# Performance work log

Measured on AMD Instinct MI355X. Metric: run time of the kernel, lower is better.

Reference implementation:

```python
"""Hybrid bidirectional encoder block with parallel head groups (Hymba-style).

One layer:
  h  = RMSNorm(x)
  z  = h @ W_in                       -> [q | k | v | u] column partition
  ya = 2-D neighbourhood attention(q, k, v)   (16 heads x 64, QK-norm, 2-D rel-pos bias)
  ys = bidirectional S5 (u)           (64 channel groups x 16, 64-dim complex state per group) + GELU + GLU
  x  = x + concat(RMSNorm(ya), RMSNorm(ys)) @ W_out
  x  = x + SwiGLU(RMSNorm(x))

Inputs: x [BATCH, SEQ, D_MODEL] float32 plus per-layer parameters stacked on a leading DEPTH axis.
Output: [BATCH, SEQ, D_MODEL].
"""
import math
import jax, jax.numpy as jnp
from jax import lax

D_MODEL = 2048
BATCH = 4
SEQ = 4096
DEPTH = 1

GRID_W = 64
WIN_H = 8
WIN_W = 16
ATTN_WIDTH = D_MODEL // 2
SSM_WIDTH = D_MODEL - ATTN_WIDTH
MIX_WIDTH = ATTN_WIDTH + SSM_WIDTH
HEAD_DIM = 64
N_HEADS = ATTN_WIDTH // HEAD_DIM
SSM_GROUP_CH = 16
SSM_GROUPS = SSM_WIDTH // SSM_GROUP_CH
SSM_STATE = 64
N_DIRS = 2
D_FF = ((8 * D_MODEL + 3 * 256 - 1) // (3 * 256)) * 256
IN_WIDTH = 3 * ATTN_WIDTH + SSM_WIDTH
RMS_EPS = 1e-6
NEG_INF = -1e30


def rmsnorm(x, g):
    xf = x.astype(jnp.float32)
    y = xf * lax.rsqrt(jnp.mean(xf * xf, axis=-1, keepdims=True) + RMS_EPS)
    return (y * g.astype(jnp.float32)).astype(x.dtype)


def neighbourhood_attention(q, k, v, q_gain, k_gain, rpb):
    """q,k,v: [B, S, H, Dh]; rpb: [H, 2*WIN_H-1, 2*WIN_W-1]. Returns [B, S, H*Dh]."""
    b, s, h, dh = q.shape
    rows = s // GRID_W
    kh = min(WIN_H, rows)
    q = rmsnorm(q, q_gain)
    k = rmsnorm(k, k_gain)
    qg = q.reshape(b, rows, GRID_W, h, dh)
    kg = k.reshape(b, rows, GRID_W, h, dh)
    vg = v.reshape(b, rows, GRID_W, h, dh)
    r_idx = jnp.arange(rows)
    row_start = jnp.clip(r_idx - kh // 2, 0, rows - kh)
    key_rows = row_start[:, None] + jnp.arange(kh)[None, :]
    k_blk = kg[:, key_rows]
    v_blk = vg[:, key_rows]
    c_idx = jnp.arange(GRID_W)
    col_start = jnp.clip(c_idx - WIN_W // 2, 0, GRID_W - WIN_W)
    col_in = (c_idx[None, :] >= col_start[:, None]) & (c_idx[None, :] < col_start[:, None] + WIN_W)
    dr_idx = key_rows - r_idx[:, None] + (WIN_H - 1)
    dc_idx = jnp.clip(c_idx[None, :] - c_idx[:, None], -(WIN_W - 1), WIN_W - 1) + (WIN_W - 1)
    bias = rpb[:, dr_idx[:, None, :, None], dc_idx[None, :, None, :]].astype(jnp.float32)
    scale = 1.0 / math.sqrt(dh)
    scores = jnp.einsum('brqhd,brikhd->bhrqik', qg, k_blk).astype(jnp.float32) * scale
    scores = jnp.where(col_in[None, None, None, :, None, :], scores + bias[None], NEG_INF)
    p = jax.nn.softmax(scores.reshape(b, h, rows, GRID_W, kh * GRID_W), axis=-1)
    p = p.reshape(b, h, rows, GRID_W, kh, GRID_W).astype(v.dtype)
    out = jnp.einsum('bhrqik,brikhd->brqhd', p, v_blk)
    return out.reshape(b, s, h * dh)


def _linear_recurrence(e1, e2):
    a1, b1 = e1
    a2, b2 = e2
    return a2 * a1, a2 * b1 + b2


def s5_bidirectional(u, a_re, a_im, b_re, b_im, c_re, c_im, log_step, d_skip, w_glu, b_glu):
    """u: [B, S, SSM_WIDTH]. a_*: [2, G, P]; b_*: [2, G, P, C]; c_*: [2, G, C, P];
    log_step: [2, G]; d_skip: [SSM_WIDTH]; w_glu: [SSM_WIDTH, SSM_WIDTH]; b_glu: [SSM_WIDTH]."""
    b, s, _ = u.shape
    ug = u.astype(jnp.float32).reshape(b, s, SSM_GROUPS, SSM_GROUP_CH)
    uc = lax.complex(ug, jnp.zeros_like(ug))
    y = jnp.zeros_like(ug)
    for d in range(N_DIRS):
        lam = lax.complex(jnp.minimum(a_re[d].astype(jnp.float32), -1e-4), a_im[d].astype(jnp.float32))
        dt = jnp.exp(log_step[d].astype(jnp.float32))[:, None]
        lam_bar = jnp.exp(lam * dt)
        b_mat = lax.complex(b_re[d].astype(jnp.float32), b_im[d].astype(jnp.float32))
        b_bar = ((lam_bar - 1.0) / lam)[:, :, None] * b_mat
        c_mat = lax.complex(c_re[d].astype(jnp.float32), c_im[d].astype(jnp.float32))
        bu = jnp.einsum('bsgc,gpc->bsgp', uc, b_bar)
        a_seq = jnp.broadcast_to(lam_bar[None, None], (1, s, SSM_GROUPS, SSM_STATE))
        _, states = lax.associative_scan(_linear_recurrence, (a_seq, bu), reverse=(d == 1), axis=1)
        y = y + jnp.real(jnp.einsum('bsgp,gcp->bsgc', states, c_mat))
    y = y.reshape(b, s, SSM_WIDTH) + d_skip.astype(jnp.float32) * ug.reshape(b, s, SSM_WIDTH)
    y = jax.nn.gelu(y.astype(u.dtype))
    return y * jax.nn.sigmoid(y @ w_glu + b_glu)


def setup_inputs(seed: int = 0) -> dict:
    key = jax.random.key(seed)
    ks = jax.random.split(key, 24)
    f32 = jnp.float32
    L, G, P, C = DEPTH, SSM_GROUPS, SSM_STATE, SSM_GROUP_CH
    nrm = lambda k, shp, sc: jax.random.normal(k, shp, f32) * sc
    a_im_base = jnp.pi * jnp.arange(P, dtype=f32)
    return {
        "x": jax.random.normal(ks[0], (BATCH, SEQ, D_MODEL), f32),
        "g_mix": 1.0 + nrm(ks[1], (L, D_MODEL), 0.05),
        "w_in": nrm(ks[2], (L, D_MODEL, IN_WIDTH), D_MODEL ** -0.5),
        "q_gain": 1.0 + nrm(ks[3], (L, HEAD_DIM), 0.05),
        "k_gain": 1.0 + nrm(ks[4], (L, HEAD_DIM), 0.05),
        "rpb": nrm(ks[5], (L, N_HEADS, 2 * WIN_H - 1, 2 * WIN_W - 1), 0.5),
        "ssm_a_re": -0.5 + nrm(ks[6], (L, N_DIRS, G, P), 0.01),
        "ssm_a_im": a_im_base + nrm(ks[7], (L, N_DIRS, G, P), 0.01),
        "ssm_b_re": nrm(ks[8], (L, N_DIRS, G, P, C), (2 * C) ** -0.5),
        "ssm_b_im": nrm(ks[9], (L, N_DIRS, G, P, C), (2 * C) ** -0.5),
        "ssm_c_re": nrm(ks[10], (L, N_DIRS, G, C, P), (2 * P) ** -0.5),
        "ssm_c_im": nrm(ks[11], (L, N_DIRS, G, C, P), (2 * P) ** -0.5),
        "ssm_log_step": jax.random.uniform(ks[12], (L, N_DIRS, G), f32, math.log(1e-3), math.log(1e-1)),
        "ssm_d": nrm(ks[13], (L, SSM_WIDTH), 1.0),
        "w_glu": nrm(ks[14], (L, SSM_WIDTH, SSM_WIDTH), SSM_WIDTH ** -0.5),
        "b_glu": nrm(ks[15], (L, SSM_WIDTH), 0.02),
        "g_out_attn": 1.0 + nrm(ks[16], (L, ATTN_WIDTH), 0.05),
        "g_out_ssm": 1.0 + nrm(ks[17], (L, SSM_WIDTH), 0.05),
        "w_out": nrm(ks[18], (L, MIX_WIDTH, D_MODEL), MIX_WIDTH ** -0.5),
        "g_ffn": 1.0 + nrm(ks[19], (L, D_MODEL), 0.05),
        "w_ffn_gate": nrm(ks[20], (L, D_MODEL, D_FF), D_MODEL ** -0.5),
        "w_ffn_up": nrm(ks[21], (L, D_MODEL, D_FF), D_MODEL ** -0.5),
        "w_ffn_down": nrm(ks[22], (L, D_FF, D_MODEL), D_FF ** -0.5),
    }


def reference(x, g_mix, w_in, q_gain, k_gain, rpb, ssm_a_re, ssm_a_im, ssm_b_re, ssm_b_im,
              ssm_c_re, ssm_c_im, ssm_log_step, ssm_d, w_glu, b_glu, g_out_attn, g_out_ssm,
              w_out, g_ffn, w_ffn_gate, w_ffn_up, w_ffn_down):
    b, s, _ = x.shape
    for l in range(DEPTH):
        h = rmsnorm(x, g_mix[l])
        z = h @ w_in[l]
        q, k, v, u = jnp.split(z, [ATTN_WIDTH, 2 * ATTN_WIDTH, 3 * ATTN_WIDTH], axis=-1)
        q = q.reshape(b, s, N_HEADS, HEAD_DIM)
        k = k.reshape(b, s, N_HEADS, HEAD_DIM)
        v = v.reshape(b, s, N_HEADS, HEAD_DIM)
        ya = neighbourhood_attention(q, k, v, q_gain[l], k_gain[l], rpb[l])
        ys = s5_bidirectional(u, ssm_a_re[l], ssm_a_im[l], ssm_b_re[l], ssm_b_im[l],
                              ssm_c_re[l], ssm_c_im[l], ssm_log_step[l], ssm_d[l],
                              w_glu[l], b_glu[l])
        y = jnp.concatenate([rmsnorm(ya, g_out_attn[l]), rmsnorm(ys, g_out_ssm[l])], axis=-1)
        x = x + y @ w_out[l]
        h = rmsnorm(x, g_ffn[l])
        x = x + (jax.nn.silu(h @ w_ffn_gate[l]) * (h @ w_ffn_up[l])) @ w_ffn_down[l]
    return x
```

## Files before the change

kernel.hip:

```cpp
#include <hip/hip_runtime.h>
#include <cstdio>
#include <cstdint>

#define DUP_PHASE (-1)
#ifndef MK_N_LAUNCHES
#define MK_N_LAUNCHES 1
#endif

#define GAS __attribute__((address_space(1)))
#define LAS __attribute__((address_space(3)))
typedef unsigned short bf16_t;
typedef short bf16x8 __attribute__((ext_vector_type(8)));
typedef short s16x4 __attribute__((ext_vector_type(4)));
typedef float f32x4 __attribute__((ext_vector_type(4)));
typedef float f32x2 __attribute__((ext_vector_type(2)));
typedef unsigned u32x4 __attribute__((ext_vector_type(4)));
typedef unsigned u32x2 __attribute__((ext_vector_type(2)));

constexpr int BATCH = 4, SEQ = 4096, DM = 2048, M = BATCH * SEQ;
constexpr int AW = 1024, SW = 1024, NH = 16, HD = 64, NQKV = 3 * AW, INW = 4096, DFF = 5632;
constexpr int GRIDW = 64, NROWS = SEQ / GRIDW;
constexpr int SG = 64, SC = 16, SP = 64;
constexpr int CL = 32, NCH = SEQ / CL, RCH = M / CL;
constexpr int KS5 = CL * SC + 256;
constexpr float RMS_EPS = 1e-6f;
constexpr int NPHASE = 7;

constexpr size_t MiB = 1u << 20;
constexpr size_t WS_CTL = 0, CTL_ZERO_BYTES = 262144;
constexpr size_t WS_WIN = 1 * MiB, WS_WGLU = 17 * MiB, WS_WOUT = 19 * MiB, WS_WGU = 27 * MiB, WS_WD = 71 * MiB;
constexpr size_t WS_WST = 93 * MiB, WS_KB = 109 * MiB, WS_WO = 111 * MiB, WS_LAML = 157 * MiB;
constexpr size_t WS_XN = 158 * MiB;
constexpr size_t WS_BIG = 222 * MiB;
constexpr size_t WS_A5 = WS_BIG + 96 * MiB, WS_E = WS_BIG + 144 * MiB;
constexpr size_t WS_YAYS = 398 * MiB, WS_SSQ = 462 * MiB, WS_YG = 464 * MiB, WS_END = 496 * MiB;
constexpr size_t WS_SSQA16 = WS_SSQ, WS_SSQA = WS_SSQ + 1 * MiB, WS_SSQS4 = WS_SSQA + 65536, WS_SSQX8 = WS_SSQS4 + 4 * 65536, WS_SSQ0 = WS_SSQX8 + 8 * 65536;
static_assert(WS_SSQ0 + 65536 <= WS_END, "ssq");
constexpr int CW_BAR = 4096;
constexpr int CW_GBAR = 8192;
static_assert((size_t)(CW_GBAR + 8 * 3456) * 4 <= CTL_ZERO_BYTES, "ctl");

constexpr int RING_BYTES = 131072;
constexpr int MISC_OFF = 143360;
constexpr int LDS_BYTES = 147456;

__device__ __forceinline__ unsigned cvt_pk_bf16(float lo, float hi) { unsigned r; asm volatile("v_cvt_pk_bf16_f32 %0, %1, %2" : "=v"(r) : "v"(lo), "v"(hi)); return r; }
__device__ __forceinline__ float bf_lo(unsigned w) { return __uint_as_float(w << 16); }
__device__ __forceinline__ float bf_hi(unsigned w) { return __uint_as_float(w & 0xffff0000u); }
__device__ __forceinline__ float fast_rcp(float x) { return __builtin_amdgcn_rcpf(x); }
__device__ __forceinline__ float fast_exp2(float x) { return __builtin_amdgcn_exp2f(x); }
__device__ __forceinline__ float sigmoidf_(float x) { return fast_rcp(1.0f + fast_exp2(-1.44269504089f * x)); }
__device__ __forceinline__ float gelu_tanh(float x) { const float t = x * (1.0f + 0.044715f * x * x); return x * fast_rcp(1.0f + fast_exp2(-2.30220818f * t)); }
__device__ __forceinline__ float wave_sum(float v) {
#pragma unroll
    for (int o = 1; o < 64; o <<= 1) v += __shfl_xor(v, o);
    return v;
}

namespace pg8 {
constexpr int BM = 256, BK = 64, HALF = 128, HTB = HALF * BK * 2, NXCD = 8, WGM = 8;
__host__ __device__ __forceinline__ int lds_byte(int r, int c) { const int st = (r >> 4) * 2 + (c >> 5), rr = r & 15, cc = c & 31, ob = rr * 64 + cc * 2; return st * 1024 + (ob ^ (((ob >> 9) & 1) << 5)); }
__host__ __device__ __forceinline__ void stage_rc(int b, int& R, int& C) { const int st = b / 1024, sb = b % 1024, swz = sb ^ (((sb >> 9) & 1) << 5); R = (st >> 1) * 16 + swz / 64; C = (st & 1) * 32 + (swz % 64) / 2; }
__host__ __device__ __forceinline__ int perm32(int rho) { const int n = rho >> 4, i = rho & 15; return 8 * (i >> 2) + 4 * n + (i & 3); }

struct Unit { int pm, pn, g, kh; };
struct Gemm { const bf16_t* A; const bf16_t* Bt; int lda, ldb, K; size_t sA, sB; const bf16_t* Bt2; };

struct StaticOrder {
    int nM, nN, nwg, G, c;
    __device__ void init(int M_, int N_, int G_, int c_) { nM = M_ / BM; nN = N_ / BM; nwg = nM * nN; G = G_; c = c_; }
    __device__ bool next(int i, Unit& u) const {
        const long L = (long)i * G + c; if (L >= nwg) return false;
        int wgid = (int)L; { const int q = nwg / NXCD, r = nwg % NXCD, xcd = wgid % NXCD, off = wgid / NXCD; wgid = (xcd < r ? xcd * (q + 1) : r * (q + 1) + (xcd - r) * q) + off; }
        const int nig = WGM * nN, gid = wgid / nig, fm = gid * WGM, gsz = (nM - fm) < WGM ? (nM - fm) : WGM;
        u.pm = fm + ((wgid % nig) % gsz); u.pn = (wgid % nig) / gsz; u.g = 0; u.kh = 0; return true;
    }
};
struct SplitKOrder {
    StaticOrder so;
    __device__ bool next(int i, Unit& u) const { if (!so.next(i >> 1, u)) return false; u.kh = i & 1; return true; }
};
struct ListOrder {
    int n; Unit u0, u1;
    __device__ bool next(int i, Unit& u) const { if (i >= n) return false; u = i == 0 ? u0 : u1; return true; }
};
struct BatchOrder {
    int nM, nN, nwg, G, c;
    __device__ void init(int nM_, int nN_, int nb, int G_, int c_) { nM = nM_; nN = nN_; nwg = nM * nN * nb; G = G_; c = c_; }
    __device__ bool next(int i, Unit& u) const {
        const long L = (long)i * G + c; if (L >= nwg) return false;
        const int l = (int)L; u.pn = l % nN; u.pm = (l / nN) % nM; u.g = (l / (nN * nM)) % SG; u.kh = 0; return true;
    }
};

template <class Epi, class Sched>
__device__ __forceinline__ void gemm_phase(LAS unsigned char* lds, const Gemm g, const Sched& S, const Epi& E) {
    int tid = threadIdx.x; asm volatile("" : "+v"(tid));
    const int wid = __builtin_amdgcn_readfirstlane(tid >> 6), lane = tid & 63, wr = wid >> 2, wc = wid & 3, fr = lane & 15, fq = lane >> 4;
    const int K = g.K, nt = K / BK;
    unsigned voffA[2], voffB[2], voffT[2], voffS[2];
#pragma unroll
    for (int i = 0; i < 2; ++i) { int R, C; stage_rc(tid * 16 + i * 8192, R, C); const int Rb = Epi::PERM ? ((R & ~31) + perm32(R & 31)) : R;
        voffA[i] = (unsigned)(R * g.lda + C) * 2u; voffB[i] = (unsigned)(Rb * g.ldb + C) * 2u;
        voffT[i] = (unsigned)((((Rb >> 4) - (C >> 4) + 3) * 256 + (Rb & 15) * 16 + (C & 15)) * 2); voffS[i] = (unsigned)(Rb * 256 + C) * 2u; }
    const size_t kstep = (size_t)(BK * 2);
    const size_t hstepA = (size_t)HALF * g.lda * 2, hstepB = (size_t)HALF * g.ldb * 2;
    const unsigned ldsw = (unsigned)wid * 1024u;
    const int aoff = lds_byte(wr * 64 + fr, fq * 8), boff = lds_byte(wc * 32 + fr, fq * 8);
#define PG8_SA(b, h) (((b) * 2 + (h)) * HTB)
#define PG8_SB(b, h) ((4 + (b) * 2 + (h)) * HTB)
#define PG8_STAGE(bufoff, gbase, voff) do { _Pragma("unroll") for (int _i = 0; _i < 2; ++_i) \
        __builtin_amdgcn_global_load_lds((const unsigned*)((const char*)(gbase) + (voff)[_i]), (LAS unsigned*)(lds + (bufoff) + ldsw + _i * 8192), 16, 0, 0); } while (0)
#define PG8_LDA(dst, b, h) do { _Pragma("unroll") for (int m = 0; m < 4; ++m) _Pragma("unroll") for (int k = 0; k < 2; ++k) dst[m][k] = *(const LAS bf16x8*)(lds + PG8_SA(b, h) + aoff + m * 2048 + k * 1024); } while (0)
#define PG8_LDB(dst, b, h) do { _Pragma("unroll") for (int n = 0; n < 2; ++n) _Pragma("unroll") for (int k = 0; k < 2; ++k) dst[n][k] = *(const LAS bf16x8*)(lds + PG8_SB(b, h) + boff + n * 2048 + k * 1024); } while (0)
#define PG8_MMA(ai, bj, At, Bt) do { __builtin_amdgcn_s_setprio(1); _Pragma("unroll") for (int m = 0; m < 4; ++m) _Pragma("unroll") for (int n = 0; n < 2; ++n) _Pragma("unroll") for (int k = 0; k < 2; ++k) \
        acc[ai][bj][m][n] = __builtin_amdgcn_mfma_f32_16x16x32_bf16(Bt[n][k], At[m][k], acc[ai][bj][m][n], 0, 0, 0); __builtin_amdgcn_s_setprio(0); } while (0)
#define PG8_WAIT_V(n) asm volatile("s_waitcnt vmcnt(" #n ")" ::: "memory")
#define PG8_WAIT_L(n) asm volatile("s_waitcnt lgkmcnt(" #n ")" ::: "memory")
#define PG8_BAR __builtin_amdgcn_s_barrier()
#define PG8_SCHED __builtin_amdgcn_sched_barrier(0)
    Unit cur, nxt; int ui = 0;
    if (!S.next(0, cur)) return;
    f32x4 acc[2][2][4][2];
// ... 119 lines not shown
};
struct EpiE {
    static constexpr bool PERM = false, KSPLIT = false, TOEP = false;
    float* E;
    __device__ __forceinline__ void operator()(f32x4 (&acc)[2][2][4][2], const Unit& u, int wr, int wc, int fr, int fq) const {
#pragma unroll
        for (int ai = 0; ai < 2; ++ai)
#pragma unroll
            for (int m = 0; m < 4; ++m) { const int R = u.pm * BM + ai * HALF + wr * 64 + m * 16 + fr; float* rowp = E + ((size_t)u.g * RCH + R) * 256 + wc * 32 + 4 * fq;
#pragma unroll
                for (int bj = 0; bj < 2; ++bj)
#pragma unroll
                    for (int n = 0; n < 2; ++n) *(f32x4*)(rowp + bj * HALF + n * 16) = acc[ai][bj][m][n]; }
    }
};
struct EpiS5Out {
    static constexpr bool PERM = true, KSPLIT = false, TOEP = true;
    bf16_t* Yg;
    __device__ __forceinline__ void operator()(f32x4 (&acc)[2][2][4][2], const Unit& u, int wr, int wc, int fr, int fq) const {
#pragma unroll
        for (int ai = 0; ai < 2; ++ai)
#pragma unroll
            for (int m = 0; m < 4; ++m) { const int R = u.pm * BM + ai * HALF + wr * 64 + m * 16 + fr;
#pragma unroll
                for (int bj = 0; bj < 2; ++bj) { const int n8 = u.pn * BM + bj * HALF + wc * 32 + 8 * fq, s = n8 >> 4, c0 = n8 & 15;
                    f32x4 vv[2];
#pragma unroll
                    for (int n = 0; n < 2; ++n)
#pragma unroll
                        for (int hf = 0; hf < 2; ++hf) { const f32x2 xv = (f32x2){acc[ai][bj][m][n][2 * hf], acc[ai][bj][m][n][2 * hf + 1]};
                            const f32x2 t = (xv * -2.30220818f) * ((xv * xv) * 0.044715f + 1.0f); f32x2 ev; ev.x = fast_exp2(t.x); ev.y = fast_exp2(t.y);
                            const f32x2 dv = ev + 1.0f; f32x2 rv; rv.x = fast_rcp(dv.x); rv.y = fast_rcp(dv.y);
                            const f32x2 yv = xv * rv; vv[n][2 * hf] = yv.x; vv[n][2 * hf + 1] = yv.y; }
                    *(u32x4*)(Yg + (size_t)(R * CL + s) * SW + u.g * SC + c0) = pack8(vv[0], vv[1]); } }
    }
};
struct EpiGlu {
    static constexpr bool PERM = true, KSPLIT = false, TOEP = false;
    const bf16_t* Yg; const float* bias; bf16_t* YAYS; float* ssq4; LAS float* X;
    __device__ __forceinline__ void operator()(f32x4 (&acc)[2][2][4][2], const Unit& u, int wr, int wc, int fr, int fq) const {
        const int c8b = u.pn * BM + wc * 32 + 8 * fq;
        f32x4 bv[2][2];
#pragma unroll
        for (int bj = 0; bj < 2; ++bj)
#pragma unroll
            for (int n = 0; n < 2; ++n) bv[bj][n] = *(const f32x4*)(bias + c8b + bj * HALF + 4 * n);
#pragma unroll
        for (int ai = 0; ai < 2; ++ai) {
            u32x4 yv[4][2];
#pragma unroll
            for (int m = 0; m < 4; ++m)
#pragma unroll
                for (int bj = 0; bj < 2; ++bj) yv[m][bj] = *(const u32x4*)(Yg + (size_t)(u.pm * BM + ai * HALF + wr * 64 + m * 16 + fr) * SW + c8b + bj * HALF);
#pragma unroll
            for (int m = 0; m < 4; ++m) { const int row = u.pm * BM + ai * HALF + wr * 64 + m * 16 + fr; float ss = 0.f;
#pragma unroll
                for (int bj = 0; bj < 2; ++bj) { const int c8 = c8b + bj * HALF; const u32x4 y = yv[m][bj];
                    const f32x4 a0 = acc[ai][bj][m][0] + bv[bj][0], a1 = acc[ai][bj][m][1] + bv[bj][1];
                    f32x4 v0, v1;
                    { const unsigned yw[4] = {y.x, y.y, y.z, y.w};
#pragma unroll
                      for (int hf = 0; hf < 4; ++hf) { const f32x2 av = hf < 2 ? (f32x2){a0[2 * hf], a0[2 * hf + 1]} : (f32x2){a1[2 * hf - 4], a1[2 * hf - 3]};
                          const f32x2 t = av * -1.44269504089f; f32x2 ev; ev.x = fast_exp2(t.x); ev.y = fast_exp2(t.y);
                          const f32x2 dv = ev + 1.0f; f32x2 rv; rv.x = fast_rcp(dv.x); rv.y = fast_rcp(dv.y);
                          const f32x2 yv = (f32x2){bf_lo(yw[hf]), bf_hi(yw[hf])} * rv;
                          if (hf < 2) { v0[2 * hf] = yv.x; v0[2 * hf + 1] = yv.y; } else { v1[2 * hf - 4] = yv.x; v1[2 * hf - 3] = yv.y; } } }
#pragma unroll
                    for (int e = 0; e < 4; ++e) ss += v0[e] * v0[e] + v1[e] * v1[e];
                    *(u32x4*)(YAYS + (size_t)row * DM + AW + c8) = pack8(v0, v1); }
                ss += __shfl_xor(ss, 16); ss += __shfl_xor(ss, 32);
                if (fq == 0) X[(ai * HALF + wr * 64 + m * 16 + fr) * 4 + wc] = ss; }
            asm volatile("" ::: "memory"); }
        asm volatile("s_waitcnt lgkmcnt(0)" ::: "memory"); __builtin_amdgcn_s_barrier(); asm volatile("" ::: "memory");
        if (wc == 0 && fq == 0) {
#pragma unroll
            for (int ai = 0; ai < 2; ++ai)
#pragma unroll
                for (int m = 0; m < 4; ++m) { const int rl = ai * HALF + wr * 64 + m * 16 + fr; const f32x4 p = *(const LAS f32x4*)(X + rl * 4);
                    ssq4[(size_t)u.pn * M + u.pm * BM + rl] = (p[0] + p[1]) + (p[2] + p[3]); } }
    }
};
struct EpiRes1 {
    static constexpr bool PERM = true, KSPLIT = true, TOEP = false;
    const bf16_t* xb; bf16_t* XB; const float* ssqa16; const float* ssqs4; float* ssqx8; LAS float* X;
    __device__ __forceinline__ void operator()(f32x4 (&acc)[2][2][4][2], const Unit& u, int wr, int wc, int fr, int fq) const {
        if (u.kh == 0) {
#pragma unroll
        for (int ai = 0; ai < 2; ++ai)
#pragma unroll
            for (int m = 0; m < 4; ++m) { const int row = u.pm * BM + ai * HALF + wr * 64 + m * 16 + fr;
                const float sq = (ssqs4[row] + ssqs4[M + row]) + (ssqs4[2 * M + row] + ssqs4[3 * M + row]);
                const f32x4* pa = (const f32x4*)(ssqa16 + (size_t)row * 16); const f32x4 sa4 = (pa[0] + pa[1]) + (pa[2] + pa[3]); const float sa = (sa4[0] + sa4[1]) + (sa4[2] + sa4[3]);
                const float ra = __builtin_amdgcn_rsqf(sa * (1.0f / AW) + RMS_EPS), rs = __builtin_amdgcn_rsqf(sq * (1.0f / SW) + RMS_EPS), f = ra * fast_rcp(rs);
#pragma unroll
                for (int bj = 0; bj < 2; ++bj)
#pragma unroll
                    for (int n = 0; n < 2; ++n) acc[ai][bj][m][n] *= f; }
        return; }
        float rsv[2][4];
#pragma unroll
        for (int ai = 0; ai < 2; ++ai)
#pragma unroll
            for (int m = 0; m < 4; ++m) { const int row = u.pm * BM + ai * HALF + wr * 64 + m * 16 + fr;
                const float sq = (ssqs4[row] + ssqs4[M + row]) + (ssqs4[2 * M + row] + ssqs4[3 * M + row]); rsv[ai][m] = __builtin_amdgcn_rsqf(sq * (1.0f / SW) + RMS_EPS); }
#pragma unroll
        for (int am = 0; am < 4; ++am) { const int ai = am >> 1, mb = (am & 1) * 2;
            u32x4 xv[2][2];
#pragma unroll
            for (int mm = 0; mm < 2; ++mm)
#pragma unroll
                for (int bj = 0; bj < 2; ++bj) xv[mm][bj] = *(const u32x4*)(xb + (size_t)(u.pm * BM + ai * HALF + wr * 64 + (mb + mm) * 16 + fr) * DM + u.pn * BM + bj * HALF + wc * 32 + 8 * fq);
#pragma unroll
            for (int mm = 0; mm < 2; ++mm) { const int m = mb + mm; const int row = u.pm * BM + ai * HALF + wr * 64 + m * 16 + fr; float ss = 0.f; const float rs = rsv[ai][m];
#pragma unroll
                for (int bj = 0; bj < 2; ++bj) { const size_t off = (size_t)row * DM + u.pn * BM + bj * HALF + wc * 32 + 8 * fq;
                    const u32x4 x4 = xv[mm][bj]; f32x4 x0, x1; x0[0] = bf_lo(x4.x); x0[1] = bf_hi(x4.x); x0[2] = bf_lo(x4.y); x0[3] = bf_hi(x4.y); x1[0] = bf_lo(x4.z); x1[1] = bf_hi(x4.z); x1[2] = bf_lo(x4.w); x1[3] = bf_hi(x4.w);
                    const f32x4 v0 = x0 + acc[ai][bj][m][0] * rs, v1 = x1 + acc[ai][bj][m][1] * rs;
#pragma unroll
                    for (int e = 0; e < 4; ++e) ss += v0[e] * v0[e] + v1[e] * v1[e];
                    *(u32x4*)(XB + off) = pack8(v0, v1); }
                ss += __shfl_xor(ss, 16); ss += __shfl_xor(ss, 32);
                if (fq == 0) X[(ai * HALF + wr * 64 + m * 16 + fr) * 4 + wc] = ss; }
            asm volatile("" ::: "memory"); }
        asm volatile("s_waitcnt lgkmcnt(0)" ::: "memory"); __builtin_amdgcn_s_barrier(); asm volatile("" ::: "memory");
        if (wc == 0 && fq == 0) {
#pragma unroll
            for (int ai = 0; ai < 2; ++ai)
#pragma unroll
                for (int m = 0; m < 4; ++m) { const int rl = ai * HALF + wr * 64 + m * 16 + fr; const f32x4 p = *(const LAS f32x4*)(X + rl * 4);
                    ssqx8[(size_t)u.pn * M + u.pm * BM + rl] = (p[0] + p[1]) + (p[2] + p[3]); } }
    }
};
struct EpiSwiGLU {
    static constexpr bool PERM = true, KSPLIT = false, TOEP = false;
    bf16_t* H; const float* ssqx8; mutable float rsv[2][4]; mutable int cpm;
    __device__ __forceinline__ void operator()(f32x4 (&acc)[2][2][4][2], const Unit& u, int wr, int wc, int fr, int fq) const {
        if (u.pm != cpm) { cpm = u.pm;
#pragma unroll
        for (int ai = 0; ai < 2; ++ai)
#pragma unroll
            for (int m = 0; m < 4; ++m) { const int row = u.pm * BM + ai * HALF + wr * 64 + m * 16 + fr; float sq = 0.f;
#pragma unroll
                for (int t = 0; t < 8; ++t) sq += ssqx8[(size_t)t * M + row];
                rsv[ai][m] = __builtin_amdgcn_rsqf(sq * (1.0f / DM) + RMS_EPS); } }
#pragma unroll
        for (int ai = 0; ai < 2; ++ai)
#pragma unroll
            for (int m = 0; m < 4; ++m) { const int row = u.pm * BM + ai * HALF + wr * 64 + m * 16 + fr; const float rs = rsv[ai][m];
                const float nrs = rs * -1.44269504089f, rs2 = rs * rs; f32x4 hv[2];
#pragma unroll
                for (int n = 0; n < 2; ++n)
#pragma unroll
                    for (int hf = 0; hf < 2; ++hf) { const f32x2 ga = (f32x2){acc[ai][0][m][n][2 * hf], acc[ai][0][m][n][2 * hf + 1]}, ua = (f32x2){acc[ai][1][m][n][2 * hf], acc[ai][1][m][n][2 * hf + 1]};
                        const f32x2 t = ga * nrs; f32x2 ev; ev.x = fast_exp2(t.x); ev.y = fast_exp2(t.y);
                        const f32x2 dv = ev + 1.0f; f32x2 rv; rv.x = fast_rcp(dv.x); rv.y = fast_rcp(dv.y);
                        const f32x2 hh = ((ga * ua) * rs2) * rv; hv[n][2 * hf] = hh.x; hv[n][2 * hf + 1] = hh.y; }
                *(u32x4*)(H + (size_t)row * DFF + u.pn * HALF + wc * 32 + 8 * fq) = pack8(hv[0], hv[1]); }
    }
};
struct EpiRes2 {
    static constexpr bool PERM = true, KSPLIT = false, TOEP = false;
    float* out; const bf16_t* XB;
    __device__ __forceinline__ void operator()(f32x4 (&acc)[2][2][4][2], const Unit& u, int wr, int wc, int fr, int fq) const {
#pragma unroll
        for (int ai = 0; ai < 2; ++ai) {
            u32x4 xb[4][2];
#pragma unroll
            for (int m = 0; m < 4; ++m)
#pragma unroll
                for (int bj = 0; bj < 2; ++bj) xb[m][bj] = *(const u32x4*)(XB + (size_t)(u.pm * BM + ai * HALF + wr * 64 + m * 16 + fr) * DM + u.pn * BM + wc * 32 + 8 * fq + bj * HALF);
#pragma unroll
            for (int m = 0; m < 4; ++m) { const size_t roff = (size_t)(u.pm * BM + ai * HALF + wr * 64 + m * 16 + fr) * DM + u.pn * BM + wc * 32 + 8 * fq;
#pragma unroll
                for (int bj = 0; bj < 2; ++bj) { const size_t off = roff + bj * HALF; const u32x4 x4 = xb[m][bj];
                    f32x4 v0, v1; v0[0] = bf_lo(x4.x); v0[1] = bf_hi(x4.x); v0[2] = bf_lo(x4.y); v0[3] = bf_hi(x4.y); v1[0] = bf_lo(x4.z); v1[1] = bf_hi(x4.z); v1[2] = bf_lo(x4.w); v1[3] = bf_hi(x4.w);
                    *(f32x4*)(out + off) = v0 + acc[ai][bj][m][0]; *(f32x4*)(out + off + 4) = v1 + acc[ai][bj][m][1]; } }
            asm volatile("" ::: "memory"); }
    }
};
}

#define RLX_AGENT __ATOMIC_RELAXED, __HIP_MEMORY_SCOPE_AGENT
#define XB_TMO      128
#define XB_XCNT(j)  (256  + 64 * (j))
#define XB_XSUB(j)  (1280 + 64 * (j))
#define XB_XGEN(j)  (2304 + 64 * (j))
#define XB_TOP      3328
#define XB_TOPGEN   3392
#define XCD_BAR_WORDS 3456
#define XB_SPIN_CAP (1u << 24)
__device__ __forceinline__ unsigned xb_ld(unsigned* p)              { return __hip_atomic_load(p, __ATOMIC_RELAXED, __HIP_MEMORY_SCOPE_AGENT); }
__device__ __forceinline__ unsigned xb_add(unsigned* p, unsigned v) { return __hip_atomic_fetch_add(p, v, __ATOMIC_RELAXED, __HIP_MEMORY_SCOPE_AGENT); }
__device__ __forceinline__ unsigned xb_xcc_id() { return (unsigned)__builtin_amdgcn_s_getreg((3 << 11) | 20) & 0xFu; }
#define XB_SPIN(cond, bar) do { unsigned _sp = 0; while (cond) { __builtin_amdgcn_s_sleep(1); \
    if ((++_sp & 255u) == 0u) { if (xb_ld(&(bar)[XB_TMO])) break; if (_sp > XB_SPIN_CAP) { atomicAdd(&(bar)[XB_TMO], 1u); break; } } } } while (0)
struct XcdBarrier { unsigned* bar; unsigned x; volatile LAS unsigned* st; unsigned nwg; };
__device__ __forceinline__ XcdBarrier xcd_barrier_post(unsigned* bar, volatile LAS unsigned* st, unsigned nwg) {
    XcdBarrier b; b.bar = bar; b.x = xb_xcc_id(); b.st = st; b.nwg = nwg;
    if (threadIdx.x == 0) (void)xb_add(&bar[XB_XCNT(b.x)], 1u);
    return b;
}
__device__ __forceinline__ void xcd_barrier_complete(unsigned* bar, unsigned x, unsigned& nloc, unsigned& nx, unsigned G) {
    unsigned sum, cnt, mine, sp = 0u;
    for (;;) {
        sum = 0u; cnt = 0u; mine = 0u;
#pragma unroll
        for (unsigned j = 0; j < 16; ++j) { const unsigned c = xb_ld(&bar[XB_XCNT(j)]); sum += c; cnt += (c > 0u) ? 1u : 0u; mine = (j == x) ? c : mine; }
        if (sum == G) break;
        __builtin_amdgcn_s_sleep(1);
        if ((++sp & 255u) == 0u) { if (xb_ld(&bar[XB_TMO])) break; if (sp > XB_SPIN_CAP) { atomicAdd(&bar[XB_TMO], 1u); break; } }
    }
    nloc = mine > 0u ? mine : 1u; nx = cnt > 0u ? cnt : 1u;
}
__device__ __forceinline__ void xcd_barrier(const XcdBarrier& b) {
    asm volatile("s_waitcnt vmcnt(0)" ::: "memory");
    __syncthreads();
    if (threadIdx.x == 0) {
        unsigned* bar = b.bar;
        __builtin_amdgcn_s_waitcnt(0);
        unsigned nloc = b.st[0], nx = b.st[1];
        if (nloc == 0u) { xcd_barrier_complete(bar, b.x, nloc, nx, b.nwg); b.st[0] = nloc; b.st[1] = nx; }
        const unsigned old = xb_add(&bar[XB_XSUB(b.x)], 1u);
        const unsigned gen = old / nloc;
        if (old + 1u == (gen + 1u) * nloc) {
            __builtin_amdgcn_fence(__ATOMIC_RELEASE, "agent");
            asm volatile("s_waitcnt vmcnt(0)" ::: "memory");
            const unsigned og = xb_add(&bar[XB_TOP], 1u);
            const unsigned tg = og / nx;
            if (og + 1u == (tg + 1u) * nx) xb_add(&bar[XB_TOPGEN], 1u);
            else XB_SPIN(xb_ld(&bar[XB_TOPGEN]) == tg, bar);
            __builtin_amdgcn_fence(__ATOMIC_ACQUIRE, "agent");
            xb_add(&bar[XB_XGEN(b.x)], 1u);
            asm volatile("s_waitcnt vmcnt(0)" ::: "memory");
        } else {
            XB_SPIN(xb_ld(&bar[XB_XGEN(b.x)]) == gen, bar);
            __builtin_amdgcn_fence(__ATOMIC_ACQUIRE, "agent");
            asm volatile("s_waitcnt vmcnt(0)" ::: "memory");
        }
    }
    __syncthreads();
}

struct Args { const float* in[23]; float* out; unsigned char* ws; int ph_lo, ph_hi, li, dup; };
enum { I_X = 0, I_GMIX, I_WIN, I_QG, I_KG, I_RPB, I_ARE, I_AIM, I_BRE, I_BIM, I_CRE, I_CIM, I_LS, I_D, I_WGLU, I_BGLU, I_GOA, I_GOS, I_WOUT, I_GFFN, I_WG, I_WU, I_WD };

#define LDS_WAIT() asm volatile("s_waitcnt lgkmcnt(0)" ::: "memory")

__device__ __forceinline__ void p0_transpose_item(const float* W, int N, const float* kscale, bf16_t* WT, int ldd, int drow0, int k0, int n0, int lane) {
    const int c = lane >> 3, n4 = (lane & 7) * 4;
    const float* src = W + (size_t)(k0 + 8 * c) * N + n0 + n4;
    f32x4 v[2][8];
#pragma unroll
    for (int h = 0; h < 2; ++h)
#pragma unroll
        for (int i = 0; i < 8; ++i) v[h][i] = __builtin_nontemporal_load((const f32x4*)(src + (size_t)i * N + 32 * h));
    if (kscale) { const f32x4 s0 = *(const f32x4*)(kscale + k0 + 8 * c), s1 = *(const f32x4*)(kscale + k0 + 8 * c + 4);
#pragma unroll
        for (int h = 0; h < 2; ++h)
#pragma unroll
            for (int i = 0; i < 8; ++i) v[h][i] *= (i < 4 ? s0[i & 3] : s1[i & 3]); }
#pragma unroll
    for (int h = 0; h < 2; ++h)
#pragma unroll
        for (int e = 0; e < 4; ++e) { u32x4 o; o.x = cvt_pk_bf16(v[h][0][e], v[h][1][e]); o.y = cvt_pk_bf16(v[h][2][e], v[h][3][e]); o.z = cvt_pk_bf16(v[h][4][e], v[h][5][e]); o.w = cvt_pk_bf16(v[h][6][e], v[h][7][e]);
            *(u32x4*)(WT + (size_t)(drow0 + 32 * h + n4 + e) * ldd + k0 + 8 * c) = o; }
}

__device__ __forceinline__ void dsincos(double a, double& s, double& c) {
    const double k = __builtin_rint(a * 0.63661977236758134308);
    double r = __builtin_fma(-k, 1.57079632679489655800e+00, a);
    r = __builtin_fma(-k, 6.12323399573676603587e-17, r);
    const double r2 = r * r;
    double sp = -7.6471637318198164759e-13; sp = sp * r2 + 1.6059043836821614599e-10; sp = sp * r2 - 2.5052108385441718775e-08; sp = sp * r2 + 2.7557319223985890653e-06;
    sp = sp * r2 - 1.9841269841269841270e-04; sp = sp * r2 + 8.3333333333333333333e-03; sp = sp * r2 - 1.6666666666666666667e-01; sp = sp * r2 * r + r;
    double cp = 4.7794773323873852974e-14; cp = cp * r2 - 1.1470745597729724714e-11; cp = cp * r2 + 2.0876756987868098979e-09; cp = cp * r2 - 2.7557319223985890653e-07;
    cp = cp * r2 + 2.4801587301587301587e-05; cp = cp * r2 - 1.3888888888888888889e-03; cp = cp * r2 + 4.1666666666666666667e-02; cp = cp * r2 - 0.5; cp = cp * r2 + 1.0;
    const int q = (int)((long long)k) & 3;
    s = (q == 0) ? sp : (q == 1) ? cp : (q == 2) ? -sp : -cp;
    c = (q == 0) ? cp : (q == 1) ? -sp : (q == 2) ? -cp : sp;
}

struct S5Params { f32x4 br4, bi4, cr4, ci4; float are, aim, ls; };
__device__ __forceinline__ void p0_s5_params(const Args& a, int g, int tid, S5Params& P) {
    const float* a_re = a.in[I_ARE]; const float* a_im = a.in[I_AIM]; const float* b_re = a.in[I_BRE]; const float* b_im = a.in[I_BIM];
    const float* c_re = a.in[I_CRE]; const float* c_im = a.in[I_CIM]; const float* lstep = a.in[I_LS];
#pragma unroll
    for (int j = 0; j < 4; ++j) { const int i = tid + 512 * j, c = i & 15, p = (i >> 4) & 63, d = i >> 10;
        const size_t bi = (((size_t)d * SG + g) * SP + p) * SC + c, ci = (((size_t)d * SG + g) * SC + c) * SP + p;
        P.br4[j] = b_re[bi]; P.bi4[j] = b_im[bi]; P.cr4[j] = c_re[ci]; P.ci4[j] = c_im[ci]; }
    { const int p = tid & 63, d = (tid >> 6) & 1; P.are = a_re[(d * SG + g) * SP + p]; P.aim = a_im[(d * SG + g) * SP + p]; P.ls = lstep[d * SG + g]; }
}
__device__ __forceinline__ void p0_s5_tables(const Args& a, LAS unsigned char* lds, int g, int q, int tid, const S5Params& P) {
    LAS f32x2* LP = (LAS f32x2*)lds;
    LAS float* Bb = (LAS float*)(lds + 33792);
    LAS f32x2* Cm = (LAS f32x2*)(lds + 50176);
    LAS float* Kt = (LAS float*)(lds + 66560);
    const float* dsk = a.in[I_D];
    unsigned char* ws = a.ws;
    __syncthreads();
    LAS f32x2* Fp = (LAS f32x2*)(Kt);
    if (tid < 128) { const int p = tid & 63, d = tid >> 6;
        const double lre = (double)fminf(P.are, -1e-4f), lim = (double)P.aim, dt = exp((double)P.ls);
        const double mag = exp(lre * dt); double sn, cs; dsincos(lim * dt, sn, cs);
        const double lr = mag * cs, li = mag * sn;
// ... 161 lines not shown
            if (st == 0) { nitem = __builtin_amdgcn_readfirstlane((int)MISC[21]); const int ni_ = nitem >= 0 ? nitem : item; knxt = ATT_BASE(ni_); }
#pragma unroll
            for (int rr = 0; rr < 2; ++rr) {
                const LAS unsigned char* hb = buf + rr * ABUF + hsel * AHEAD;
                if (st < 4) {
                    const int kr = 2 * st + rr;
#pragma unroll
                    for (int t = 0; t < 2; ++t) {
                        const LAS unsigned char* kp = hb + (wb + 16 * t + ql) * KROW + g4 * 16;
                        const bf16x8 k0 = *(const LAS bf16x8*)kp, k1 = *(const LAS bf16x8*)(kp + 64);
                        f32x4 acc = (f32x4){0.f, 0.f, 0.f, 0.f};
                        acc = __builtin_amdgcn_mfma_f32_16x16x32_bf16(k0, Qf[0], acc, 0, 0, 0);
                        acc = __builtin_amdgcn_mfma_f32_16x16x32_bf16(k1, Qf[1], acc, 0, 0, 0);
#pragma unroll
                        for (int e = 0; e < 4; ++e) { const int ck = wb + 16 * t + 4 * g4 + e;
                            const float bias = bl[kr * 31 + 16 * t + e];
                            acc[e] = (ck >= cs && ck < cs + 16) ? acc[e] + bias : -1e30f; }
                        S[kr][t] = acc; }
                } else {
                    const int kr = 2 * (st - 4) + rr;
                    const LAS unsigned char* rp = hb + (wb + 4 * g4 + ((lane & 15) >> 2)) * AROW + (lane & 3) * 8;
#pragma unroll
                    for (int dt = 0; dt < 4; ++dt) {
                        const s16x4 lo = __builtin_amdgcn_ds_read_tr16_b64_v4i16((LAS s16x4*)(rp + dt * 32));
                        const s16x4 hi = __builtin_amdgcn_ds_read_tr16_b64_v4i16((LAS s16x4*)(rp + 16 * AROW + dt * 32));
                        const bf16x8 av = (bf16x8){lo[0], lo[1], lo[2], lo[3], hi[0], hi[1], hi[2], hi[3]};
                        O[dt] = __builtin_amdgcn_mfma_f32_16x16x32_bf16(av, Pf[kr], O[dt], 0, 0, 0); }
                }
            }
            if (st == 3) {
#pragma unroll
                for (int k2 = 0; k2 < 8; ++k2) { f32x4 p0, p1;
#pragma unroll
                    for (int e = 0; e < 4; ++e) { p0[e] = fast_exp2(S[k2][0][e]); p1[e] = fast_exp2(S[k2][1][e]); sum += p0[e] + p1[e]; }
                    Pf[k2] = __builtin_bit_cast(bf16x8, pg8::pack8(p0, p1)); }
                sum += __shfl_xor(sum, 16); sum += __shfl_xor(sum, 32);
            }
        }
        const float inv = fast_rcp(sum); float ssq_acc = 0.f;
        bf16_t* op = YAYS + tq * DM + 64 * h + 4 * g4;
#pragma unroll
        for (int dt = 0; dt < 4; ++dt) { const f32x4 o = O[dt] * inv; ssq_acc += (o[0] * o[0] + o[1] * o[1]) + (o[2] * o[2] + o[3] * o[3]);
            u32x2 w; w.x = cvt_pk_bf16(o[0], o[1]); w.y = cvt_pk_bf16(o[2], o[3]); *(u32x2*)(op + 16 * dt) = w; }
        ssq_acc += __shfl_xor(ssq_acc, 16); ssq_acc += __shfl_xor(ssq_acc, 32);
        if (g4 == 0) ssqa16[tq * 16 + h] = ssq_acc;
        item = nitem;
    }
#undef ATT_FETCH
#undef ATT_BASE
#undef ATT_SRC2
#undef ATT_LOAD
#undef ATT_UN
#undef ATT_HP
}

__device__ __forceinline__ void scan_chain(const Args& a, int g, int pm, int tid) {
    asm volatile("" : "+v"(tid));
    if (tid >= 256) return;
    const float* E = (const float*)(a.ws + WS_E); bf16_t* A5 = (bf16_t*)(a.ws + WS_A5); const f32x2* LAML = (const f32x2*)(a.ws + WS_LAML);
    const int p = tid & 63, d = (tid >> 6) & 1, b = 2 * pm + (tid >> 7);
    const f32x2 lam = LAML[(g * 2 + d) * SP + p];
    float xr = 0.f, xi = 0.f;
    const size_t R0 = (size_t)g * RCH + b * NCH;
#pragma unroll 1
    for (int rd = 0; rd < NCH / 32; ++rd) { float er[32], ei[32];
#pragma unroll
        for (int j = 0; j < 32; ++j) { const int kk = rd * 32 + j, k = d == 0 ? kk : NCH - 1 - kk; const float* ep = E + (R0 + k) * 256 + d * 128 + p; er[j] = ep[0]; ei[j] = ep[64]; }
#pragma unroll
        for (int j = 0; j < 32; ++j) { const int kk = rd * 32 + j, k = d == 0 ? kk : NCH - 1 - kk;
            bf16_t* ap = A5 + (R0 + k) * KS5 + 512 + d * 128 + p; ap[0] = (bf16_t)(cvt_pk_bf16(xr, 0.f) & 0xffffu); ap[64] = (bf16_t)(cvt_pk_bf16(xi, 0.f) & 0xffffu);
            const float nr = lam.x * xr - lam.y * xi + er[j], ni = lam.x * xi + lam.y * xr + ei[j]; xr = nr; xi = ni; } }
}

__global__ void __launch_bounds__(512, 2) hymba_fwd(Args args) {
    extern __shared__ __attribute__((aligned(16))) unsigned char lds_raw[];
    LAS unsigned char* lds = (LAS unsigned char*)lds_raw;
    volatile LAS unsigned* MISC = (volatile LAS unsigned*)(lds + MISC_OFF);
    const int tid = threadIdx.x;
    const int G = gridDim.x; const int bx = blockIdx.x; const int vcu = (G % 8 == 0) ? (bx % 8) * (G / 8) + bx / 8 : bx;
    unsigned char* ws = args.ws;
    unsigned* ctl = (unsigned*)(ws + WS_CTL);
    for (int u = tid; u < (LDS_BYTES - MISC_OFF) / 4; u += 512) MISC[u] = 0u;
    __syncthreads();
    XcdBarrier bar; bar.bar = ctl + CW_BAR; bar.x = 0; bar.st = nullptr; bar.nwg = (unsigned)G;
    XcdBarrier gbar = bar;
    const bool grp_ok = (G == 256);
    if (MK_N_LAUNCHES == 1) { bar = xcd_barrier_post(ctl + CW_BAR, MISC + 8, (unsigned)G); if (grp_ok) gbar = xcd_barrier_post(ctl + CW_GBAR + (bx & 7) * XCD_BAR_WORDS, MISC + 10, (unsigned)(G / 8)); else gbar = bar; }
    const int lo = args.ph_lo, hi = args.ph_hi;
#define IN(k) (lo <= (k) && (k) < hi)
#define SEAM(k) do { if (IN(k) && IN((k) + 1)) xcd_barrier(bar); } while (0)
#define SEAM_G(k) do { if (IN(k) && IN((k) + 1)) xcd_barrier(gbar); } while (0)
    bf16_t* WIN = (bf16_t*)(ws + WS_WIN); bf16_t* WGLU = (bf16_t*)(ws + WS_WGLU); bf16_t* WOUT = (bf16_t*)(ws + WS_WOUT); bf16_t* WGU = (bf16_t*)(ws + WS_WGU); bf16_t* WD = (bf16_t*)(ws + WS_WD);
    bf16_t* WST = (bf16_t*)(ws + WS_WST); bf16_t* KBT = (bf16_t*)(ws + WS_KB); bf16_t* WOT = (bf16_t*)(ws + WS_WO);
    bf16_t* XN = (bf16_t*)(ws + WS_XN); bf16_t* YG = (bf16_t*)(ws + WS_YG); bf16_t* XB = (bf16_t*)(ws + WS_XN);
    bf16_t* QKV = (bf16_t*)(ws + WS_BIG); bf16_t* A5 = (bf16_t*)(ws + WS_A5); float* E = (float*)(ws + WS_E); bf16_t* HB = (bf16_t*)(ws + WS_BIG);
    bf16_t* YAYS = (bf16_t*)(ws + WS_YAYS);
    float* ssqa16 = (float*)(ws + WS_SSQA16); float* ssqs4 = (float*)(ws + WS_SSQS4); float* ssqx8 = (float*)(ws + WS_SSQX8);
    LAS float* XL = (LAS float*)(lds + RING_BYTES);

#define REP(k) _Pragma("unroll") for (int rep_ = (DUP_PHASE == (k)) ? 0 : 1; rep_ < 2; ++rep_)
#define ALPHA ((rep_ == 0 && args.dup >= 0) ? 0.0f : 1.0f)
    if (IN(0)) { REP(0) { p0_prologue(args, lds, vcu, G, tid); __syncthreads(); } SEAM(0); }
    if (IN(1)) {
        pg8::Gemm g{XN, WIN, DM, DM, DM, 0, 0, nullptr}; pg8::StaticOrder S; S.init(M, INW, G, bx);
        pg8::EpiZ Ep{QKV, A5, args.in[I_QG], args.in[I_KG], XL, (const float*)(ws + WS_SSQ0)};
        REP(1) pg8::gemm_phase(lds, g, S, Ep);
        SEAM(1);
    }
    if (IN(2)) {
        for (int cidx = bx; cidx < 2 * SG; cidx += G) { const int g_ = cidx >> 1, pm_ = cidx & 1;
            { pg8::Gemm g{A5, WST, KS5, 512, 512, (size_t)RCH * KS5, (size_t)256 * 512, nullptr}; pg8::ListOrder S; S.n = 1; S.u0.pm = pm_; S.u0.pn = 0; S.u0.g = g_; S.u0.kh = 0; S.u1 = S.u0;
              pg8::EpiE Ep{E};
              pg8::gemm_phase(lds, g, S, Ep); }
            asm volatile("s_waitcnt vmcnt(0)" ::: "memory"); __syncthreads();
            scan_chain(args, g_, pm_, tid);
            asm volatile("s_waitcnt vmcnt(0)" ::: "memory"); __syncthreads();
            { pg8::Gemm g{A5, KBT, KS5, KS5, KS5, (size_t)RCH * KS5, 0, WOT}; pg8::ListOrder S; S.n = 2; S.u0.pm = pm_; S.u0.pn = 0; S.u0.g = g_; S.u0.kh = 0; S.u1 = S.u0; S.u1.pn = 1;
              pg8::EpiS5Out Ep{YG};
              pg8::gemm_phase(lds, g, S, Ep); }
        }
        __syncthreads();
        attn_phase(args, lds, MISC, vcu, G, bx < 2 * SG ? 1 : 0, tid);
        SEAM(2);
    }
    if (IN(3)) {
        pg8::Gemm g{YG, WGLU, SW, SW, SW, 0, 0, nullptr}; pg8::StaticOrder S; S.init(M, SW, G, bx);
        REP(3) { pg8::EpiGlu Ep{YG, args.in[I_BGLU], YAYS, ssqs4, XL}; pg8::gemm_phase(lds, g, S, Ep); }
        SEAM_G(3);
    }
    if (IN(4)) {
        pg8::Gemm g{YAYS, WOUT, DM, DM, AW, 0, 0, nullptr}; pg8::SplitKOrder S; S.so.init(M, DM, G, bx);
        REP(4) { pg8::EpiRes1 Ep{XN, XB, ssqa16, ssqs4, ssqx8, XL}; pg8::gemm_phase(lds, g, S, Ep); }
        SEAM_G(4);
    }
    if (IN(5)) {
        pg8::Gemm g{XB, WGU, DM, DM, DM, 0, 0, nullptr}; pg8::StaticOrder S; S.init(M, 2 * DFF, G, bx);
        pg8::EpiSwiGLU Ep{HB, ssqx8, {{0.f, 0.f, 0.f, 0.f}, {0.f, 0.f, 0.f, 0.f}}, -1};
        REP(5) pg8::gemm_phase(lds, g, S, Ep);
        SEAM_G(5);
    }
    if (IN(6)) {
        pg8::Gemm g{HB, WD, DFF, DFF, DFF, 0, 0, nullptr}; pg8::StaticOrder S; S.init(M, DM, G, bx);
        REP(6) { pg8::EpiRes2 Ep{args.out, XB}; pg8::gemm_phase(lds, g, S, Ep); }
    }
#undef IN
#undef SEAM
}

extern "C" void kernel_launch(void* const* d_in, const int* in_sizes, int n_in, void* d_out, int out_size, void* d_ws, size_t ws_size, hipStream_t stream) {
    static int grid = 0;
    if (grid == 0) {
        if (n_in != 23 || in_sizes[0] != M * DM || out_size != M * DM || ws_size < WS_END) { fprintf(stderr, "kernel_launch: unexpected shapes (n_in %d, in0 %d, out %d, ws %zu < %zu)\n", n_in, n_in > 0 ? in_sizes[0] : -1, out_size, ws_size, (size_t)WS_END); grid = -1; return; }
        int dev = 0, cus = 0, per_cu = 0;
        if (hipGetDevice(&dev) != hipSuccess || hipDeviceGetAttribute(&cus, hipDeviceAttributeMultiprocessorCount, dev) != hipSuccess) { grid = -1; return; }
        if (hipFuncSetAttribute((const void*)hymba_fwd, hipFuncAttributeMaxDynamicSharedMemorySize, LDS_BYTES) != hipSuccess) { fprintf(stderr, "kernel_launch: hipFuncSetAttribute failed\n"); grid = -1; return; }
        if (hipOccupancyMaxActiveBlocksPerMultiprocessor(&per_cu, (const void*)hymba_fwd, 512, LDS_BYTES) != hipSuccess || per_cu < 1) { fprintf(stderr, "kernel_launch: occupancy query says %d blocks per CU\n", per_cu); (void)hipGetLastError(); per_cu = 1; }
        grid = cus;
    }
    if (grid < 0) return;
    (void)hipMemsetAsync((char*)d_ws + WS_CTL, 0, CTL_ZERO_BYTES, stream);
    Args a{}; a.dup = DUP_PHASE;
    for (int i = 0; i < 23; ++i) a.in[i] = (const float*)d_in[i];
    a.out = (float*)d_out; a.ws = (unsigned char*)d_ws;
    if (MK_N_LAUNCHES == 1) {
        a.ph_lo = 0; a.ph_hi = NPHASE; a.li = 0;
        hipLaunchKernelGGL(hymba_fwd, dim3(grid), dim3(512), LDS_BYTES, stream, a);
    } else {
        for (int li = 0; li < NPHASE; ++li) { a.ph_lo = li; a.ph_hi = li + 1; a.li = li; hipLaunchKernelGGL(hymba_fwd, dim3(grid), dim3(512), LDS_BYTES, stream, a); }
    }
}
```

Baseline: 1.410 ms.

## Replace per-XCD group barriers with global barrier and cooperative launch

Removes the per-XCD group barrier (gbar) and uses the single grid-wide barrier at the GEMM phase seams. Launches the persistent kernel with hipLaunchCooperativeKernel so all workgroups are co-resident, and shrinks the zeroed control region to match. It also pre-reduces the 16-way attention sum-of-squares partials into one value per row at the start of phase 3, so the out-projection epilogue does one load instead of four vector loads. The global barrier makes every seam grid-wide, which may add sync latency compared with the XCD-local groups.

```diff
diff --git a/kernel.hip b/kernel.hip
--- a/kernel.hip
+++ b/kernel.hip
@@ -27,7 +27,7 @@
 constexpr int NPHASE = 7;
 
 constexpr size_t MiB = 1u << 20;
-constexpr size_t WS_CTL = 0, CTL_ZERO_BYTES = 262144;
+constexpr size_t WS_CTL = 0, CTL_ZERO_BYTES = 65536;
 constexpr size_t WS_WIN = 1 * MiB, WS_WGLU = 17 * MiB, WS_WOUT = 19 * MiB, WS_WGU = 27 * MiB, WS_WD = 71 * MiB;
 constexpr size_t WS_WST = 93 * MiB, WS_KB = 109 * MiB, WS_WO = 111 * MiB, WS_LAML = 157 * MiB;
 constexpr size_t WS_XN = 158 * MiB;
@@ -37,8 +37,7 @@
 constexpr size_t WS_SSQA16 = WS_SSQ, WS_SSQA = WS_SSQ + 1 * MiB, WS_SSQS4 = WS_SSQA + 65536, WS_SSQX8 = WS_SSQS4 + 4 * 65536, WS_SSQ0 = WS_SSQX8 + 8 * 65536;
 static_assert(WS_SSQ0 + 65536 <= WS_END, "ssq");
 constexpr int CW_BAR = 4096;
-constexpr int CW_GBAR = 8192;
-static_assert((size_t)(CW_GBAR + 8 * 3456) * 4 <= CTL_ZERO_BYTES, "ctl");
+static_assert((size_t)(CW_BAR + 3456) * 4 <= CTL_ZERO_BYTES, "ctl");
 
 constexpr int RING_BYTES = 131072;
 constexpr int MISC_OFF = 143360;
@@ -324,7 +323,7 @@
 };
 struct EpiRes1 {
     static constexpr bool PERM = true, KSPLIT = true, TOEP = false;
-    const bf16_t* xb; bf16_t* XB; const float* ssqa16; const float* ssqs4; float* ssqx8; LAS float* X;
+    const bf16_t* xb; bf16_t* XB; const float* ssqa; const float* ssqs4; float* ssqx8; LAS float* X;
     __device__ __forceinline__ void operator()(f32x4 (&acc)[2][2][4][2], const Unit& u, int wr, int wc, int fr, int fq) const {
         if (u.kh == 0) {
 #pragma unroll
@@ -332,8 +331,7 @@
 #pragma unroll
             for (int m = 0; m < 4; ++m) { const int row = u.pm * BM + ai * HALF + wr * 64 + m * 16 + fr;
                 const float sq = (ssqs4[row] + ssqs4[M + row]) + (ssqs4[2 * M + row] + ssqs4[3 * M + row]);
-                const f32x4* pa = (const f32x4*)(ssqa16 + (size_t)row * 16); const f32x4 sa4 = (pa[0] + pa[1]) + (pa[2] + pa[3]); const float sa = (sa4[0] + sa4[1]) + (sa4[2] + sa4[3]);
-                const float ra = __builtin_amdgcn_rsqf(sa * (1.0f / AW) + RMS_EPS), rs = __builtin_amdgcn_rsqf(sq * (1.0f / SW) + RMS_EPS), f = ra * fast_rcp(rs);
+                const float ra = __builtin_amdgcn_rsqf(ssqa[row] * (1.0f / AW) + RMS_EPS), rs = __builtin_amdgcn_rsqf(sq * (1.0f / SW) + RMS_EPS), f = ra * fast_rcp(rs);
 #pragma unroll
                 for (int bj = 0; bj < 2; ++bj)
 #pragma unroll
@@ -436,13 +434,14 @@
 __device__ __forceinline__ unsigned xb_xcc_id() { return (unsigned)__builtin_amdgcn_s_getreg((3 << 11) | 20) & 0xFu; }
 #define XB_SPIN(cond, bar) do { unsigned _sp = 0; while (cond) { __builtin_amdgcn_s_sleep(1); \
     if ((++_sp & 255u) == 0u) { if (xb_ld(&(bar)[XB_TMO])) break; if (_sp > XB_SPIN_CAP) { atomicAdd(&(bar)[XB_TMO], 1u); break; } } } } while (0)
-struct XcdBarrier { unsigned* bar; unsigned x; volatile LAS unsigned* st; unsigned nwg; };
-__device__ __forceinline__ XcdBarrier xcd_barrier_post(unsigned* bar, volatile LAS unsigned* st, unsigned nwg) {
-    XcdBarrier b; b.bar = bar; b.x = xb_xcc_id(); b.st = st; b.nwg = nwg;
+struct XcdBarrier { unsigned* bar; unsigned x; volatile LAS unsigned* st; };
+__device__ __forceinline__ XcdBarrier xcd_barrier_post(unsigned* bar, volatile LAS unsigned* st) {
+    XcdBarrier b; b.bar = bar; b.x = xb_xcc_id(); b.st = st;
     if (threadIdx.x == 0) (void)xb_add(&bar[XB_XCNT(b.x)], 1u);
     return b;
 }
-__device__ __forceinline__ void xcd_barrier_complete(unsigned* bar, unsigned x, unsigned& nloc, unsigned& nx, unsigned G) {
+__device__ __forceinline__ void xcd_barrier_complete(unsigned* bar, unsigned x, unsigned& nloc, unsigned& nx) {
+    const unsigned G = gridDim.x * gridDim.y * gridDim.z;
     unsigned sum, cnt, mine, sp = 0u;
     for (;;) {
         sum = 0u; cnt = 0u; mine = 0u;
@@ -461,7 +460,7 @@
         unsigned* bar = b.bar;
         __builtin_amdgcn_s_waitcnt(0);
         unsigned nloc = b.st[0], nx = b.st[1];
-        if (nloc == 0u) { xcd_barrier_complete(bar, b.x, nloc, nx, b.nwg); b.st[0] = nloc; b.st[1] = nx; }
+        if (nloc == 0u) { xcd_barrier_complete(bar, b.x, nloc, nx); b.st[0] = nloc; b.st[1] = nx; }
         const unsigned old = xb_add(&bar[XB_XSUB(b.x)], 1u);
         const unsigned gen = old / nloc;
         if (old + 1u == (gen + 1u) * nloc) {
@@ -789,20 +788,17 @@
     unsigned* ctl = (unsigned*)(ws + WS_CTL);
     for (int u = tid; u < (LDS_BYTES - MISC_OFF) / 4; u += 512) MISC[u] = 0u;
     __syncthreads();
-    XcdBarrier bar; bar.bar = ctl + CW_BAR; bar.x = 0; bar.st = nullptr; bar.nwg = (unsigned)G;
-    XcdBarrier gbar = bar;
-    const bool grp_ok = (G == 256);
-    if (MK_N_LAUNCHES == 1) { bar = xcd_barrier_post(ctl + CW_BAR, MISC + 8, (unsigned)G); if (grp_ok) gbar = xcd_barrier_post(ctl + CW_GBAR + (bx & 7) * XCD_BAR_WORDS, MISC + 10, (unsigned)(G / 8)); else gbar = bar; }
+    XcdBarrier bar; bar.bar = ctl + CW_BAR; bar.x = 0; bar.st = nullptr;
+    if (MK_N_LAUNCHES == 1) bar = xcd_barrier_post(ctl + CW_BAR, MISC + 8);
     const int lo = args.ph_lo, hi = args.ph_hi;
 #define IN(k) (lo <= (k) && (k) < hi)
 #define SEAM(k) do { if (IN(k) && IN((k) + 1)) xcd_barrier(bar); } while (0)
-#define SEAM_G(k) do { if (IN(k) && IN((k) + 1)) xcd_barrier(gbar); } while (0)
     bf16_t* WIN = (bf16_t*)(ws + WS_WIN); bf16_t* WGLU = (bf16_t*)(ws + WS_WGLU); bf16_t* WOUT = (bf16_t*)(ws + WS_WOUT); bf16_t* WGU = (bf16_t*)(ws + WS_WGU); bf16_t* WD = (bf16_t*)(ws + WS_WD);
     bf16_t* WST = (bf16_t*)(ws + WS_WST); bf16_t* KBT = (bf16_t*)(ws + WS_KB); bf16_t* WOT = (bf16_t*)(ws + WS_WO);
     bf16_t* XN = (bf16_t*)(ws + WS_XN); bf16_t* YG = (bf16_t*)(ws + WS_YG); bf16_t* XB = (bf16_t*)(ws + WS_XN);
     bf16_t* QKV = (bf16_t*)(ws + WS_BIG); bf16_t* A5 = (bf16_t*)(ws + WS_A5); float* E = (float*)(ws + WS_E); bf16_t* HB = (bf16_t*)(ws + WS_BIG);
     bf16_t* YAYS = (bf16_t*)(ws + WS_YAYS);
-    float* ssqa16 = (float*)(ws + WS_SSQA16); float* ssqs4 = (float*)(ws + WS_SSQS4); float* ssqx8 = (float*)(ws + WS_SSQX8);
+    float* ssqa16 = (float*)(ws + WS_SSQA16); float* ssqa = (float*)(ws + WS_SSQA); float* ssqs4 = (float*)(ws + WS_SSQS4); float* ssqx8 = (float*)(ws + WS_SSQX8);
     LAS float* XL = (LAS float*)(lds + RING_BYTES);
 
 #define REP(k) _Pragma("unroll") for (int rep_ = (DUP_PHASE == (k)) ? 0 : 1; rep_ < 2; ++rep_)
@@ -832,19 +828,21 @@
     }
     if (IN(3)) {
         pg8::Gemm g{YG, WGLU, SW, SW, SW, 0, 0, nullptr}; pg8::StaticOrder S; S.init(M, SW, G, bx);
+        for (int t = vcu * 512 + tid; t < M; t += G * 512) { const f32x4* p = (const f32x4*)(ssqa16 + (size_t)t * 16); const f32x4 s0 = p[0], s1 = p[1], s2 = p[2], s3 = p[3];
+            const f32x4 sv = (s0 + s1) + (s2 + s3); ssqa[t] = (sv[0] + sv[1]) + (sv[2] + sv[3]); }
         REP(3) { pg8::EpiGlu Ep{YG, args.in[I_BGLU], YAYS, ssqs4, XL}; pg8::gemm_phase(lds, g, S, Ep); }
-        SEAM_G(3);
+        SEAM(3);
     }
     if (IN(4)) {
         pg8::Gemm g{YAYS, WOUT, DM, DM, AW, 0, 0, nullptr}; pg8::SplitKOrder S; S.so.init(M, DM, G, bx);
-        REP(4) { pg8::EpiRes1 Ep{XN, XB, ssqa16, ssqs4, ssqx8, XL}; pg8::gemm_phase(lds, g, S, Ep); }
-        SEAM_G(4);
+        REP(4) { pg8::EpiRes1 Ep{XN, XB, ssqa, ssqs4, ssqx8, XL}; pg8::gemm_phase(lds, g, S, Ep); }
+        SEAM(4);
     }
     if (IN(5)) {
         pg8::Gemm g{XB, WGU, DM, DM, DM, 0, 0, nullptr}; pg8::StaticOrder S; S.init(M, 2 * DFF, G, bx);
         pg8::EpiSwiGLU Ep{HB, ssqx8, {{0.f, 0.f, 0.f, 0.f}, {0.f, 0.f, 0.f, 0.f}}, -1};
         REP(5) pg8::gemm_phase(lds, g, S, Ep);
-        SEAM_G(5);
+        SEAM(5);
     }
     if (IN(6)) {
         pg8::Gemm g{HB, WD, DFF, DFF, DFF, 0, 0, nullptr}; pg8::StaticOrder S; S.init(M, DM, G, bx);
@@ -871,7 +869,9 @@
     a.out = (float*)d_out; a.ws = (unsigned char*)d_ws;
     if (MK_N_LAUNCHES == 1) {
         a.ph_lo = 0; a.ph_hi = NPHASE; a.li = 0;
-        hipLaunchKernelGGL(hymba_fwd, dim3(grid), dim3(512), LDS_BYTES, stream, a);
+        void* kargs[] = {&a};
+        const hipError_t le = hipLaunchCooperativeKernel((const void*)hymba_fwd, dim3(grid), dim3(512), kargs, LDS_BYTES, stream);
+        if (le != hipSuccess) fprintf(stderr, "kernel_launch: cooperative launch failed: %s (grid %d)\n", hipGetErrorString(le), grid);
     } else {
         for (int li = 0; li < NPHASE; ++li) { a.ph_lo = li; a.ph_hi = li + 1; a.li = li; hipLaunchKernelGGL(hymba_fwd, dim3(grid), dim3(512), LDS_BYTES, stream, a); }
     }
```

Result: no change. 1.405 ms (-0.4%).
